# Kernel tuning notes

Hardware: AMD Instinct MI355X
Metric: run time of the kernel (lower is better)

## Reference

```python
import jax
import jax.numpy as jnp
from jax import lax
import numpy as np

D_MODEL = 1024
BATCH = 16
SEQ = 256
DEPTH = 4
DEC_BATCH = 4
DEC_SEQ = 2048
PAST_LEN = 256

GRID_W = 64
N_MIXERS = 3
N_POOL = len(range(0, DEPTH, N_MIXERS))
N_MLA = len(range(1, DEPTH, N_MIXERS))
N_NA = len(range(2, DEPTH, N_MIXERS))

POOL_WINDOWS = (2, 4, 8, 16)
POOL_GROUPS = len(POOL_WINDOWS)
POOL_GROUP_DIM = D_MODEL // POOL_GROUPS

MLA_HEADS = 8
QK_NOPE = 128
QK_ROPE = 64
V_HEAD = 128
Q_LORA = D_MODEL // 2
KV_LORA = D_MODEL // 4
MLA_WIDTH = MLA_HEADS * V_HEAD
MLA_SCALE = (QK_NOPE + QK_ROPE) ** -0.5

NA_HEADS = 16
NA_HEAD_DIM = 64
NA_WIDTH = NA_HEADS * NA_HEAD_DIM
NA_WIN_R = 8
NA_WIN_C = 16
NA_Q_COLS = 16
NA_K_COLS = 2 * NA_WIN_C
NA_SCALE = NA_HEAD_DIM ** -0.5

Q_BLOCK = 128
ROPE_BASE = 10000.0
LN_EPS = 1e-5
RMS_EPS = 1e-6
NEG_INF = -1e30
DEEPNORM_ALPHA = (2 * DEPTH) ** 0.25
DEEPNORM_BETA = (8 * DEPTH) ** -0.25


def layer_norm(x, g, b):
    xf = x.astype(jnp.float32)
    mu = jnp.mean(xf, -1, keepdims=True)
    var = jnp.mean(jnp.square(xf - mu), -1, keepdims=True)
    return ((xf - mu) * lax.rsqrt(var + LN_EPS) * g + b).astype(x.dtype)


def rms_norm(x, g):
    xf = x.astype(jnp.float32)
    return (xf * lax.rsqrt(jnp.mean(xf * xf, -1, keepdims=True) + RMS_EPS) * g).astype(x.dtype)


def adaln(cond, w, b):
    m = jax.nn.silu(cond) @ w + b
    return jnp.split(m[:, None, :], 3, axis=-1)


def axial_rope(x):
    L, dr = x.shape[1], x.shape[-1]
    nf = dr // 4
    inv = ROPE_BASE ** (-jnp.arange(nf, dtype=jnp.float32) / nf)
    t = jnp.arange(L)
    pos = jnp.stack([t // GRID_W, t % GRID_W], -1).astype(jnp.float32)
    ang = pos[:, :, None] * inv
    shape = (1, L) + (1,) * (x.ndim - 3) + (2, nf)
    cos = jnp.cos(ang).reshape(shape)
    sin = jnp.sin(ang).reshape(shape)
    xs = x.astype(jnp.float32).reshape(x.shape[:-1] + (2, 2 * nf))
    x1, x2 = jnp.split(xs, 2, axis=-1)
    out = jnp.concatenate([x1 * cos - x2 * sin, x1 * sin + x2 * cos], -1)
    return out.reshape(x.shape).astype(x.dtype)


def blocked_attention(q, k, v, scale):
    B, Lq, H, dk = q.shape
    nb = Lq // Q_BLOCK
    qb = q.reshape(B, nb, Q_BLOCK, H, dk).transpose(1, 0, 2, 3, 4)

    def one_block(qblk):
        s = jnp.einsum('bqhd,bkhd->bhqk', qblk, k).astype(jnp.float32) * scale
        p = jax.nn.softmax(s, axis=-1)
        return jnp.einsum('bhqk,bkhd->bqhd', p.astype(v.dtype), v)

    o = lax.map(one_block, qb)
    return o.transpose(1, 0, 2, 3, 4).reshape(B, Lq, H, v.shape[-1])


def pool_branch(h, w_in, w_grp, scale, w_out):
    u, z = jnp.split(h @ w_in, 2, axis=-1)
    B, L, _ = u.shape
    ug = u.reshape(B, L, POOL_GROUPS, POOL_GROUP_DIM).astype(jnp.float32)
    csum = jnp.concatenate([jnp.zeros_like(ug[:, :1]), jnp.cumsum(ug, axis=1)], axis=1)
    t = jnp.arange(L)[:, None]
    w = jnp.array(POOL_WINDOWS)[None, :]
    lo = jnp.clip(t - w // 2, 0, L)
    hi = jnp.clip(t + w - w // 2, 0, L)
    gi = jnp.arange(POOL_GROUPS)[None, :]
    win_sum = csum[:, hi, gi] - csum[:, lo, gi]
    cnt = (hi - lo).astype(jnp.float32)[None, :, :, None]
    mixed = (win_sum / cnt - ug).astype(h.dtype)
    mixed = jnp.einsum('blgc,gcd->blgd', mixed, w_grp).reshape(B, L, D_MODEL) * scale
    return (mixed * jax.nn.silu(z)) @ w_out


def mla_inputs(h, w_in, q_norm, w_uq, kv_norm):
    B, L, _ = h.shape
    cq, ckv, kr, z = jnp.split(h @ w_in, [Q_LORA, Q_LORA + KV_LORA, Q_LORA + KV_LORA + QK_ROPE], axis=-1)
    q = (rms_norm(cq, q_norm) @ w_uq).reshape(B, L, MLA_HEADS, QK_NOPE + QK_ROPE)
    return q, rms_norm(ckv, kv_norm), kr, z


def mla_keys_values(ckv, kr, w_ukv):
    B, L, _ = ckv.shape
    kv = (ckv @ w_ukv).reshape(B, L, MLA_HEADS, QK_NOPE + V_HEAD)
    k_nope, v = jnp.split(kv, [QK_NOPE], axis=-1)
    k = jnp.concatenate([k_nope, jnp.broadcast_to(kr[:, :, None, :], (B, L, MLA_HEADS, QK_ROPE))], axis=-1)
    return k, v


def mla_context(h, w_in, q_norm, w_uq, kv_norm, w_ukv, w_out):
    B, L, _ = h.shape
    q, ckv, kr, z = mla_inputs(h, w_in, q_norm, w_uq, kv_norm)
    k, v = mla_keys_values(ckv, kr, w_ukv)
    o = blocked_attention(q, k, v, MLA_SCALE)
    y = (o.reshape(B, L, MLA_WIDTH) * jax.nn.silu(z)) @ w_out
    return y, ckv, kr


def mla_latent(h, ckv_ctx, kr_ctx, w_in, q_norm, w_uq, kv_norm, w_ukv, w_out):
    B, L, _ = h.shape
    q, ckv, kr, z = mla_inputs(h, w_in, q_norm, w_uq, kv_norm)
    q = jnp.concatenate([q[..., :QK_NOPE], axial_rope(q[..., QK_NOPE:])], axis=-1)
    k_ctx, v_ctx = mla_keys_values(ckv_ctx, kr_ctx, w_ukv)
    k_lat, v_lat = mla_keys_values(ckv, axial_rope(kr), w_ukv)
    k = jnp.concatenate([k_ctx, k_lat], axis=1)
    v = jnp.concatenate([v_ctx, v_lat], axis=1)
    o = blocked_attention(q, k, v, MLA_SCALE)
    return (o.reshape(B, L, MLA_WIDTH) * jax.nn.silu(z)) @ w_out


def na_inputs(h, w_in):
    B, L, _ = h.shape
    q, k, v, z = jnp.split(h @ w_in, 4, axis=-1)
    shp = (B, L, NA_HEADS, NA_HEAD_DIM)
    return q.reshape(shp), k.reshape(shp), v.reshape(shp), z


def na_context(h, w_in, w_out):
    B, L, _ = h.shape
    q, k, v, z = na_inputs(h, w_in)
    o = blocked_attention(q, k, v, NA_SCALE)
    y = (o.reshape(B, L, NA_WIDTH) * jax.nn.silu(z)) @ w_out
    return y, k, v


def neighbourhood_attention(q, k, v, k_ctx, v_ctx, rpb):
    B, L, H, dh = q.shape
    rows = L // GRID_W
    kr = min(NA_WIN_R, rows)
    ncb = GRID_W // NA_Q_COLS
    qcols = np.arange(GRID_W).reshape(ncb, NA_Q_COLS)
    cstart = np.clip(qcols - NA_WIN_C // 2, 0, GRID_W - NA_WIN_C)
    bstart = np.clip(np.arange(ncb) * NA_Q_COLS - NA_WIN_C // 2, 0, GRID_W - NA_K_COLS)
    kcols = bstart[:, None] + np.arange(NA_K_COLS)
    col_valid = (kcols[:, None, :] >= cstart[:, :, None]) & (kcols[:, None, :] < cstart[:, :, None] + NA_WIN_C)
    dc_idx = np.clip(kcols[:, None, :] - qcols[:, :, None] + NA_WIN_C - 1, 0, 2 * NA_WIN_C - 2)
    qg = q.reshape(B, rows, GRID_W, H, dh).transpose(1, 0, 2, 3, 4)
    kg = k.reshape(B, rows, GRID_W, H, dh)
    vg = v.reshape(B, rows, GRID_W, H, dh)
    n_loc = kr * NA_K_COLS

    def row_block(args):
        r, q_r = args
        rs = jnp.clip(r - kr // 2, 0, rows - kr)
        kb = lax.dynamic_slice_in_dim(kg, rs, kr, axis=1)[:, :, kcols]
        vb = lax.dynamic_slice_in_dim(vg, rs, kr, axis=1)[:, :, kcols]
        qb = q_r.reshape(B, ncb, NA_Q_COLS, H, dh)
        s_loc = jnp.einsum('bjqhd,bajkhd->bhjqak', qb, kb).astype(jnp.float32) * NA_SCALE
        dr_idx = rs + jnp.arange(kr) - r + NA_WIN_R - 1
        bias = rpb[:, dr_idx[:, None, None, None], dc_idx[None]]
        s_loc = s_loc + bias.transpose(0, 2, 3, 1, 4)[None].astype(jnp.float32)
        s_loc = jnp.where(col_valid[None, None, :, :, None, :], s_loc, NEG_INF)
        s_loc = s_loc.reshape(B, H, ncb, NA_Q_COLS, n_loc)
        s_ctx = jnp.einsum('bjqhd,bchd->bhjqc', qb, k_ctx).astype(jnp.float32) * NA_SCALE
        p = jax.nn.softmax(jnp.concatenate([s_loc, s_ctx], axis=-1), axis=-1).astype(v.dtype)
        p_loc = p[..., :n_loc].reshape(B, H, ncb, NA_Q_COLS, kr, NA_K_COLS)
        o = jnp.einsum('bhjqak,bajkhd->bjqhd', p_loc, vb) + jnp.einsum('bhjqc,bchd->bjqhd', p[..., n_loc:], v_ctx)
        return o.reshape(B, GRID_W, H, dh)

    o = lax.map(row_block, (jnp.arange(rows), qg))
    return o.transpose(1, 0, 2, 3, 4).reshape(B, L, H * dh)


def na_latent(h, k_ctx, v_ctx, w_in, rpb, w_out):
    q, k, v, z = na_inputs(h, w_in)
    o = neighbourhood_attention(q, k, v, k_ctx, v_ctx, rpb)
    return (o * jax.nn.silu(z)) @ w_out


def setup_inputs(seed: int = 0) -> dict:
    key = jax.random.key(seed)
    ks = jax.random.split(key, 25)
    f32 = jnp.float32
    nrm = lambda k, shape, s=1.0: jax.random.normal(k, shape, f32) * s
    D = D_MODEL
    return {
        'x_prompt': nrm(ks[0], (BATCH, SEQ, D)),
        'x_sample': nrm(ks[1], (DEC_BATCH, DEC_SEQ, D)),
        'cache_mla_ckv': nrm(ks[2], (DEC_BATCH, N_MLA, PAST_LEN, KV_LORA)),
        'cache_mla_krope': nrm(ks[3], (DEC_BATCH, N_MLA, PAST_LEN, QK_ROPE)),
        'cache_na_k': nrm(ks[4], (DEC_BATCH, N_NA, PAST_LEN, NA_HEADS, NA_HEAD_DIM)),
        'cache_na_v': nrm(ks[5], (DEC_BATCH, N_NA, PAST_LEN, NA_HEADS, NA_HEAD_DIM)),
        'c': nrm(ks[6], (DEC_BATCH, D)),
        'c_ctx': nrm(ks[7], (D,)),
        'ada_w': nrm(ks[8], (DEPTH, D, 3 * D), 0.5 * D ** -0.5),
        'ada_b': nrm(ks[9], (DEPTH, 3 * D), 0.02),
        'ln_g': 1.0 + nrm(ks[10], (DEPTH, D), 0.02),
        'ln_b': nrm(ks[11], (DEPTH, D), 0.02),
        'pool_w_in': nrm(ks[12], (N_POOL, D, 2 * D), D ** -0.5),
        'pool_w_grp': nrm(ks[13], (N_POOL, POOL_GROUPS, POOL_GROUP_DIM, POOL_GROUP_DIM), POOL_GROUP_DIM ** -0.5),
        'pool_scale': 1.0 + nrm(ks[14], (N_POOL, D), 0.02),
        'pool_w_out': nrm(ks[15], (N_POOL, D, D), DEEPNORM_BETA * D ** -0.5),
        'mla_w_in': nrm(ks[16], (N_MLA, D, Q_LORA + KV_LORA + QK_ROPE + MLA_WIDTH), D ** -0.5),
        'mla_q_norm': 1.0 + nrm(ks[17], (N_MLA, Q_LORA), 0.02),
        'mla_w_uq': nrm(ks[18], (N_MLA, Q_LORA, MLA_HEADS * (QK_NOPE + QK_ROPE)), Q_LORA ** -0.5),
        'mla_kv_norm': 1.0 + nrm(ks[19], (N_MLA, KV_LORA), 0.02),
        'mla_w_ukv': nrm(ks[20], (N_MLA, KV_LORA, MLA_HEADS * (QK_NOPE + V_HEAD)), KV_LORA ** -0.5),
        'mla_w_out': nrm(ks[21], (N_MLA, MLA_WIDTH, D), DEEPNORM_BETA * MLA_WIDTH ** -0.5),
        'na_w_in': nrm(ks[22], (N_NA, D, 4 * NA_WIDTH), D ** -0.5),
        'na_rpb': nrm(ks[23], (N_NA, NA_HEADS, 2 * NA_WIN_R - 1, 2 * NA_WIN_C - 1), 0.1),
        'na_w_out': nrm(ks[24], (N_NA, NA_WIDTH, D), DEEPNORM_BETA * NA_WIDTH ** -0.5),
    }


def reference(x_prompt, x_sample, cache_mla_ckv, cache_mla_krope, cache_na_k, cache_na_v, c, c_ctx,
              ada_w, ada_b, ln_g, ln_b, pool_w_in, pool_w_grp, pool_scale, pool_w_out,
              mla_w_in, mla_q_norm, mla_w_uq, mla_kv_norm, mla_w_ukv, mla_w_out,
              na_w_in, na_rpb, na_w_out):
    yp = x_prompt
    ys = x_sample
# ... rest of the reference not shown
```

## Files before the change

kernel.hip:

```cpp
#include <hip/hip_runtime.h>
#include <hip/hip_cooperative_groups.h>
#include <stdint.h>
#include <string.h>
#include <stdio.h>
namespace cg = cooperative_groups;

#ifndef MULTI_LAUNCH
#define MULTI_LAUNCH 0
#endif

typedef __attribute__((ext_vector_type(8))) short bf16x8;
typedef __attribute__((ext_vector_type(4))) float f32x4;
typedef __attribute__((ext_vector_type(16))) float f32x16;
typedef __attribute__((ext_vector_type(4))) uint32_t u32x4;
typedef unsigned short u16;
#define DI __device__ __forceinline__
#define MFMA32(a, b, c) __builtin_amdgcn_mfma_f32_32x32x16_bf16((a), (b), (c), 0, 0, 0)
#define MFMA16(a, b, c) __builtin_amdgcn_mfma_f32_16x16x32_bf16((a), (b), (c), 0, 0, 0)

constexpr int TC = 4096, TL = 8192, T = 12288;
constexpr int KVR = 4096 + 4 * 2304;
constexpr float LOG2E = 1.4426950408889634f;
constexpr float ALPHA = 1.681792830507429f;
constexpr float MLA_QS = 0.07216878364870323f * LOG2E;
constexpr float NA_QS = 0.125f * LOG2E;
constexpr int SMEM_BYTES = 81920;
constexpr int NPHASE = 22;

constexpr size_t OUT_YS = 4194304, OUT_CKV = 12582912, OUT_KR = 13631488, OUT_NAK = 13893632, OUT_NAV = 18087936;

struct MatDesc { const float* src; u16* dst; int K, Nsrc, Ndst, tile0; };

struct Params {
  const float *x_prompt, *x_sample, *cache_ckv, *cache_kr, *cache_nak, *cache_nav, *c, *c_ctx, *ada_w, *ada_b, *ln_g, *ln_b;
  const float *pool_scale, *mla_q_norm, *mla_kv_norm, *na_rpb;
  float* out;
  float* mod;
  u16 *H, *SZ;
  u16 *Wpin, *Wgrp, *Wpout, *Wmin, *Wuq, *Wukv, *Wmout, *Wnin, *Wnout;
  u16 *U, *MIX, *PM;
  float* RAW; u16 *AO, *CQN, *CKVN, *KR, *Q, *KN, *VT;
  u16 *NQ, *NK, *NVT, *NAO;
  unsigned* bar;
  MatDesc mats[18];
  int nmat_tiles; int pad0;
};

DI float bf2f(u16 v) { return __uint_as_float(((uint32_t)v) << 16); }
DI u16 f2bf(float x) { uint32_t u = __float_as_uint(x); u += 0x7fffu + ((u >> 16) & 1u); return (u16)(u >> 16); }
DI uint32_t pk2(float a, float b) { return (uint32_t)f2bf(a) | ((uint32_t)f2bf(b) << 16); }
DI float silu(float v) { return v / (1.f + __expf(-v)); }
DI int cond_of(int t) { return t < TC ? 0 : 1 + ((t - TC) >> 11); }
DI int kvrow_of(int t) { return t < TC ? t : TC + ((t - TC) >> 11) * 2304 + 256 + ((t - TC) & 2047); }
DI int perm16(int key) { const int k = key & 15; return (key & ~15) | (k & 3) | ((k >> 1) & 4) | ((k << 1) & 8); }
DI float wave_sum(float v) {
#pragma unroll
  for (int o = 32; o >= 1; o >>= 1) v += __shfl_xor(v, o);
  return v;
}

#define XB_TMO      128
#define XB_XCNT(j)  (256  + 64 * (j))
#define XB_XSUB(j)  (1280 + 64 * (j))
#define XB_XGEN(j)  (2304 + 64 * (j))
#define XB_TOP      3328
#define XB_TOPGEN   3392
#define XCD_BAR_WORDS 3456
#define XB_SPIN_CAP (1u << 22)
#define LAS __attribute__((address_space(3)))
DI unsigned xb_ld(unsigned* p) { return __hip_atomic_load(p, __ATOMIC_RELAXED, __HIP_MEMORY_SCOPE_AGENT); }
DI unsigned xb_add(unsigned* p, unsigned v) { return __hip_atomic_fetch_add(p, v, __ATOMIC_RELAXED, __HIP_MEMORY_SCOPE_AGENT); }
DI unsigned xb_xcc_id() { return (unsigned)__builtin_amdgcn_s_getreg((3 << 11) | 20) & 0xFu; }
#define XB_SPIN(cond, bar) do { unsigned _sp = 0; while (cond) { __builtin_amdgcn_s_sleep(1); \
    if ((++_sp & 255u) == 0u) { if (xb_ld(&(bar)[XB_TMO])) break; if (_sp > XB_SPIN_CAP) { atomicAdd(&(bar)[XB_TMO], 1u); break; } } } } while (0)
struct XcdBarrier { unsigned* bar; unsigned x; unsigned nloc, nx; };
DI XcdBarrier xcd_barrier_post(unsigned* bar) {
  XcdBarrier b; b.bar = bar; b.x = xb_xcc_id(); b.nloc = 0u; b.nx = 0u;
  if (threadIdx.x == 0) (void)xb_add(&bar[XB_XCNT(b.x)], 1u);
  return b;
}
DI void xcd_barrier_complete(unsigned* bar, unsigned x, unsigned& nloc, unsigned& nx) {
  const unsigned G = gridDim.x * gridDim.y * gridDim.z;
  unsigned sum, cnt, mine, sp = 0u;
  for (;;) {
    sum = 0u; cnt = 0u; mine = 0u;
#pragma unroll
    for (unsigned j = 0; j < 16; ++j) { const unsigned c = xb_ld(&bar[XB_XCNT(j)]); sum += c; cnt += (c > 0u) ? 1u : 0u; mine = (j == x) ? c : mine; }
    if (sum == G) break;
    __builtin_amdgcn_s_sleep(1);
    if ((++sp & 255u) == 0u) { if (xb_ld(&bar[XB_TMO])) break; if (sp > XB_SPIN_CAP) { atomicAdd(&bar[XB_TMO], 1u); break; } }
  }
  nloc = mine > 0u ? mine : 1u; nx = cnt > 0u ? cnt : 1u;
}
DI void xcd_barrier(XcdBarrier& b) {
  asm volatile("s_waitcnt vmcnt(0)" ::: "memory");
  __syncthreads();
  unsigned nloc = b.nloc, nx = b.nx;
  if (threadIdx.x == 0) {
    unsigned* bar = b.bar;
    __builtin_amdgcn_s_waitcnt(0);
    if (nloc == 0u) { xcd_barrier_complete(bar, b.x, nloc, nx); }
    const unsigned old = xb_add(&bar[XB_XSUB(b.x)], 1u);
    const unsigned gen = old / nloc;
    if (old + 1u == (gen + 1u) * nloc) {
      __builtin_amdgcn_fence(__ATOMIC_RELEASE, "agent");
      asm volatile("s_waitcnt vmcnt(0)" ::: "memory");
      const unsigned og = xb_add(&bar[XB_TOP], 1u);
      const unsigned tg = og / nx;
      if (og + 1u == (tg + 1u) * nx) xb_add(&bar[XB_TOPGEN], 1u);
      else XB_SPIN(xb_ld(&bar[XB_TOPGEN]) == tg, bar);
      __builtin_amdgcn_fence(__ATOMIC_ACQUIRE, "agent");
      xb_add(&bar[XB_XGEN(b.x)], 1u);
      asm volatile("s_waitcnt vmcnt(0)" ::: "memory");
    } else {
      XB_SPIN(xb_ld(&bar[XB_XGEN(b.x)]) == gen, bar);
      __builtin_amdgcn_fence(__ATOMIC_ACQUIRE, "agent");
      asm volatile("s_waitcnt vmcnt(0)" ::: "memory");
    }
  }
  if (threadIdx.x < 64) { b.nloc = __builtin_amdgcn_readfirstlane(nloc); b.nx = __builtin_amdgcn_readfirstlane(nx); }
  __syncthreads();
}

template <int MI, class Epi>
DI void gemm_tile(const u16* __restrict__ A, int lda, const u16* __restrict__ Bt, int ldb, int K, int m0, int n0, int nout_off,
                  char* smem, const Epi& epi) {
  constexpr int BM = 64 * MI, ASTG = BM * 128;
  const int tid = threadIdx.x, lane = tid & 63, wid = tid >> 6;
  const int wm = wid >> 1, wn = wid & 1, l31 = lane & 31, lh = lane >> 5;
  char* As = smem;
  char* Bs = smem + 2 * ASTG;
  const int srow = tid >> 3;
  const int scc = ((tid & 7) ^ ((tid >> 4) & 7)) * 8;
// ... 204 lines not shown
    } else {
      size_t base; int Lk, key;
      if (m < TC) { base = (size_t)(m >> 8) * (8 * 128 * 256); Lk = 256; key = m & 255; }
      else { const int r2 = m - TC; const int b = r2 / 2304; key = r2 - b * 2304; Lk = 2304; base = (size_t)16 * 8 * 128 * 256 + (size_t)b * (8 * 128 * 2304); }
      u16* vp = VT + base + (size_t)(head * 128 + off - 128) * Lk + perm16(key);
#pragma unroll
      for (int g = 0; g < 4; g++)
#pragma unroll
        for (int e = 0; e < 4; e++) vp[(size_t)(8 * g + 4 * lh + e) * Lk] = f2bf(a[4 * g + e]);
    }
  }
};
struct EpiNaG1 {
  u16 *NQ, *NK, *NVT, *SZ; float *st_k, *st_v;
  DI void operator()(int m, int nb, int lh, const f32x16& a) const {
    if (nb < 1024) {
#pragma unroll
      for (int g = 0; g < 4; g++) {
        uint2 v; v.x = pk2(a[4 * g] * NA_QS, a[4 * g + 1] * NA_QS); v.y = pk2(a[4 * g + 2] * NA_QS, a[4 * g + 3] * NA_QS);
        *(uint2*)(NQ + (size_t)m * 1024 + nb + 8 * g + 4 * lh) = v;
      }
    } else if (nb < 2048) {
      const size_t kr = (size_t)kvrow_of(m) * 1024 + (nb - 1024);
#pragma unroll
      for (int g = 0; g < 4; g++) {
        uint2 v; v.x = pk2(a[4 * g], a[4 * g + 1]); v.y = pk2(a[4 * g + 2], a[4 * g + 3]);
        *(uint2*)(NK + kr + 8 * g + 4 * lh) = v;
        if (m < TC) { float4 r; r.x = a[4 * g]; r.y = a[4 * g + 1]; r.z = a[4 * g + 2]; r.w = a[4 * g + 3];
          *(float4*)(st_k + (size_t)m * 1024 + (nb - 1024) + 8 * g + 4 * lh) = r; }
      }
    } else if (nb < 3072) {
      const int c0 = nb - 2048;
      size_t base; int Lk, key;
      if (m < TC) { base = (size_t)(m >> 8) * (1024 * 256); Lk = 256; key = perm16(m & 255); }
      else { const int b = (m - TC) >> 11; key = 256 + ((m - TC) & 2047); Lk = 2304; base = (size_t)16 * 1024 * 256 + (size_t)b * (1024 * 2304); }
      u16* vp = NVT + base + (size_t)c0 * Lk + key;
#pragma unroll
      for (int g = 0; g < 4; g++) {
#pragma unroll
        for (int e = 0; e < 4; e++) vp[(size_t)(8 * g + 4 * lh + e) * Lk] = f2bf(a[4 * g + e]);
        if (m < TC) { float4 r; r.x = a[4 * g]; r.y = a[4 * g + 1]; r.z = a[4 * g + 2]; r.w = a[4 * g + 3];
          *(float4*)(st_v + (size_t)m * 1024 + c0 + 8 * g + 4 * lh) = r; }
      }
    } else {
#pragma unroll
      for (int g = 0; g < 4; g++) {
        uint2 v; v.x = pk2(silu(a[4 * g]), silu(a[4 * g + 1])); v.y = pk2(silu(a[4 * g + 2]), silu(a[4 * g + 3]));
        *(uint2*)(SZ + (size_t)m * 1024 + (nb - 3072) + 8 * g + 4 * lh) = v;
      }
    }
  }
};

template <int NSA, int NSB, int NDT>
DI void attn_dense_wave(const u16* __restrict__ qrow, const u16* __restrict__ kA, int kAstride, const u16* __restrict__ kB,
                        const u16* __restrict__ vt, int Lk, int nkeys, const u16* __restrict__ szrow, u16* __restrict__ orow) {
  const int lane = threadIdx.x & 63, l31 = lane & 31, lh = lane >> 5;
  bf16x8 qf[NSA + NSB];
#pragma unroll
  for (int s = 0; s < NSA + NSB; s++) qf[s] = *(const bf16x8*)(qrow + s * 16 + lh * 8);
  f32x16 o[NDT];
#pragma unroll
  for (int d = 0; d < NDT; d++)
#pragma unroll
    for (int r = 0; r < 16; r++) o[d][r] = 0.f;
  float m = -1e30f, l = 0.f;
  for (int k0 = 0; k0 < nkeys; k0 += 32) {
    f32x16 sa;
#pragma unroll
    for (int r = 0; r < 16; r++) sa[r] = 0.f;
    const u16* kp = kA + (size_t)(k0 + l31) * kAstride + lh * 8;
#pragma unroll
    for (int s = 0; s < NSA; s++) sa = MFMA32(*(const bf16x8*)(kp + s * 16), qf[s], sa);
    if (NSB > 0) {
      const u16* kp2 = kB + (size_t)(k0 + l31) * 64 + lh * 8;
#pragma unroll
      for (int s = 0; s < NSB; s++) sa = MFMA32(*(const bf16x8*)(kp2 + s * 16), qf[NSA + s], sa);
    }
    float mx = sa[0];
#pragma unroll
    for (int r = 1; r < 16; r++) mx = fmaxf(mx, sa[r]);
    mx = fmaxf(mx, __shfl_xor(mx, 32));
    const float mn = fmaxf(m, mx);
    const float alpha = exp2f(m - mn);
    m = mn;
    float ps = 0.f;
#pragma unroll
    for (int r = 0; r < 16; r++) { sa[r] = exp2f(sa[r] - mn); ps += sa[r]; }
    l = l * alpha + ps;
#pragma unroll
    for (int d = 0; d < NDT; d++)
#pragma unroll
      for (int r = 0; r < 16; r++) o[d][r] *= alpha;
#pragma unroll
    for (int sp = 0; sp < 2; sp++) {
      u32x4 pw;
      pw[0] = pk2(sa[8 * sp + 0], sa[8 * sp + 1]); pw[1] = pk2(sa[8 * sp + 2], sa[8 * sp + 3]);
      pw[2] = pk2(sa[8 * sp + 4], sa[8 * sp + 5]); pw[3] = pk2(sa[8 * sp + 6], sa[8 * sp + 7]);
      const bf16x8 pf = __builtin_bit_cast(bf16x8, pw);
#pragma unroll
      for (int d = 0; d < NDT; d++) {
        const u16* vp = vt + (size_t)(d * 32 + l31) * Lk + k0 + 16 * sp + 4 * lh;
        const uint2 lo = *(const uint2*)vp, hi = *(const uint2*)(vp + 8);
        u32x4 vw; vw[0] = lo.x; vw[1] = lo.y; vw[2] = hi.x; vw[3] = hi.y;
        o[d] = MFMA32(__builtin_bit_cast(bf16x8, vw), pf, o[d]);
      }
    }
  }
  l += __shfl_xor(l, 32);
  const float inv = 1.f / l;
#pragma unroll
  for (int d = 0; d < NDT; d++)
#pragma unroll
    for (int g = 0; g < 4; g++) {
      const int d0 = d * 32 + 8 * g + 4 * lh;
      const uint2 z = *(const uint2*)(szrow + d0);
      uint2 v;
      v.x = pk2(o[d][4 * g] * inv * bf2f((u16)(z.x & 0xffff)), o[d][4 * g + 1] * inv * bf2f((u16)(z.x >> 16)));
      v.y = pk2(o[d][4 * g + 2] * inv * bf2f((u16)(z.y & 0xffff)), o[d][4 * g + 3] * inv * bf2f((u16)(z.y >> 16)));
      *(uint2*)(orow + d0) = v;
    }
}


template <int NSA, int NSB, int NDT>
DI void attn_dense_block(char* smem, const u16* __restrict__ qrow, const u16* __restrict__ kA, int kAstride, const u16* __restrict__ kB,
                         const u16* __restrict__ vt, int Lk, int nkeys, const u16* __restrict__ szrow, u16* __restrict__ orow) {
  constexpr int NS = NSA + NSB, DK = 16 * NS, KST = DK + 8, DV = 32 * NDT, VST = 72;
  constexpr int CA = NSA * 2, CB = NSB * 2;
  constexpr int NLA = 64 * CA / 256, NLB = 64 * CB / 256, NLV = DV * 8 / 256;
  const int tid = threadIdx.x, lane = tid & 63, l31 = lane & 31, lh = lane >> 5;
  u16* Ks = (u16*)smem;
  u16* Vs = Ks + 64 * KST;
  u32x4 ra[NLA], rb[NLB > 0 ? NLB : 1], rv[NLV];
  bf16x8 qf[NS];
#pragma unroll
  for (int s = 0; s < NS; s++) qf[s] = *(const bf16x8*)(qrow + s * 16 + lh * 8);
  f32x16 o[NDT];
#pragma unroll
  for (int d = 0; d < NDT; d++)
#pragma unroll
    for (int r = 0; r < 16; r++) o[d][r] = 0.f;
  float m = -1e30f, l = 0.f;

    {
#pragma unroll
      for (int i = 0; i < NLA; i++) { const int c = tid + 256 * i; const int row = c / CA, cc = c % CA;
        ra[i] = *(const u32x4*)(kA + (size_t)((0) + row) * kAstride + cc * 8); }
      if constexpr (NLB > 0) {
#pragma unroll
        for (int i = 0; i < NLB; i++) { const int c = tid + 256 * i; const int row = c / CB, cc = c % CB;
          rb[i] = *(const u32x4*)(kB + (size_t)((0) + row) * 64 + cc * 8); }
      }
#pragma unroll
      for (int i = 0; i < NLV; i++) { const int c = tid + 256 * i; const int row = c >> 3, cc = c & 7;
        rv[i] = *(const u32x4*)(vt + (size_t)row * Lk + (0) + cc * 8); }
    }
  __syncthreads();
    {
#pragma unroll
      for (int i = 0; i < NLA; i++) { const int c = tid + 256 * i; const int row = c / CA, cc = c % CA;
        *(u32x4*)(Ks + row * KST + cc * 8) = ra[i]; }
      if constexpr (NLB > 0) {
#pragma unroll
        for (int i = 0; i < NLB; i++) { const int c = tid + 256 * i; const int row = c / CB, cc = c % CB;
          *(u32x4*)(Ks + row * KST + NSA * 16 + cc * 8) = rb[i]; }
      }
#pragma unroll
      for (int i = 0; i < NLV; i++) { const int c = tid + 256 * i; const int row = c >> 3, cc = c & 7;
        *(u32x4*)(Vs + row * VST + cc * 8) = rv[i]; }
    }
  __syncthreads();
  for (int k0 = 0; k0 < nkeys; k0 += 64) {
    const bool more = (k0 + 64) < nkeys;
    const int kn = more ? k0 + 64 : k0;
    {
#pragma unroll
      for (int i = 0; i < NLA; i++) { const int c = tid + 256 * i; const int row = c / CA, cc = c % CA;
        ra[i] = *(const u32x4*)(kA + (size_t)(kn + row) * kAstride + cc * 8); }
      if constexpr (NLB > 0) {
#pragma unroll
        for (int i = 0; i < NLB; i++) { const int c = tid + 256 * i; const int row = c / CB, cc = c % CB;
          rb[i] = *(const u32x4*)(kB + (size_t)(kn + row) * 64 + cc * 8); }
      }
#pragma unroll
      for (int i = 0; i < NLV; i++) { const int c = tid + 256 * i; const int row = c >> 3, cc = c & 7;
        rv[i] = *(const u32x4*)(vt + (size_t)row * Lk + kn + cc * 8); }
    }
#pragma unroll 1
    for (int hh = 0; hh < 2; hh++) {
      f32x16 s0;
#pragma unroll
      for (int r = 0; r < 16; r++) s0[r] = 0.f;
      const u16* kp = Ks + (hh * 32 + l31) * KST + lh * 8;
#pragma unroll
      for (int s = 0; s < NS; s++) {
        s0 = MFMA32(*(const bf16x8*)(kp + s * 16), qf[s], s0);
        if ((s & 3) == 3 && s + 1 < NS) __builtin_amdgcn_sched_barrier(0);
      }
      float mx = s0[0];
#pragma unroll
      for (int r = 1; r < 16; r++) mx = fmaxf(mx, s0[r]);
      mx = fmaxf(mx, __shfl_xor(mx, 32));
      if (__any(mx > m + 8.f)) {
        const float mn = fmaxf(m, mx);
        const float alpha = exp2f(m - mn);
        m = mn;
        l *= alpha;
#pragma unroll
        for (int d = 0; d < NDT; d++)
#pragma unroll
          for (int r = 0; r < 16; r++) o[d][r] *= alpha;
      }
      float ps = 0.f;
#pragma unroll
      for (int r = 0; r < 16; r++) { s0[r] = exp2f(s0[r] - m); ps += s0[r]; }
      l += ps;
      const u16* vp = Vs + l31 * VST + hh * 32 + lh * 8;
#pragma unroll
      for (int sp = 0; sp < 2; sp++) {
        u32x4 pw;
        pw[0] = pk2(s0[8 * sp + 0], s0[8 * sp + 1]); pw[1] = pk2(s0[8 * sp + 2], s0[8 * sp + 3]);
        pw[2] = pk2(s0[8 * sp + 4], s0[8 * sp + 5]); pw[3] = pk2(s0[8 * sp + 6], s0[8 * sp + 7]);
        const bf16x8 pf = __builtin_bit_cast(bf16x8, pw);
#pragma unroll
        for (int d = 0; d < NDT; d++) o[d] = MFMA32(*(const bf16x8*)(vp + d * 32 * VST + sp * 16), pf, o[d]);
      }
    }
    __syncthreads();
    if (more)
    {
#pragma unroll
      for (int i = 0; i < NLA; i++) { const int c = tid + 256 * i; const int row = c / CA, cc = c % CA;
        *(u32x4*)(Ks + row * KST + cc * 8) = ra[i]; }
      if constexpr (NLB > 0) {
#pragma unroll
        for (int i = 0; i < NLB; i++) { const int c = tid + 256 * i; const int row = c / CB, cc = c % CB;
          *(u32x4*)(Ks + row * KST + NSA * 16 + cc * 8) = rb[i]; }
      }
#pragma unroll
      for (int i = 0; i < NLV; i++) { const int c = tid + 256 * i; const int row = c >> 3, cc = c & 7;
        *(u32x4*)(Vs + row * VST + cc * 8) = rv[i]; }
    }
    __syncthreads();
  }
  l += __shfl_xor(l, 32);
  const float inv = 1.f / l;
#pragma unroll
  for (int d = 0; d < NDT; d++)
#pragma unroll
    for (int g = 0; g < 4; g++) {
      const int d0 = d * 32 + 8 * g + 4 * lh;
      const uint2 z = *(const uint2*)(szrow + d0);
      uint2 v;
      v.x = pk2(o[d][4 * g] * inv * bf2f((u16)(z.x & 0xffff)), o[d][4 * g + 1] * inv * bf2f((u16)(z.x >> 16)));
      v.y = pk2(o[d][4 * g + 2] * inv * bf2f((u16)(z.y & 0xffff)), o[d][4 * g + 3] * inv * bf2f((u16)(z.y >> 16)));
      *(uint2*)(orow + d0) = v;
    }
}

DI void attn_na_wave(const Params& p, int b, int h, int r, int j) {
  const int lane = threadIdx.x & 63, l15 = lane & 15, q4 = lane >> 4;
  const int t = TC + b * 2048 + r * 64 + j * 16 + l15;
  const u16* qrow = p.NQ + (size_t)t * 1024 + h * 64;
  const bf16x8 qf0 = *(const bf16x8*)(qrow + q4 * 8);
  const bf16x8 qf1 = *(const bf16x8*)(qrow + 32 + q4 * 8);
  const int rs = min(max(r - 4, 0), 24);
  const int bstart = min(max(j * 16 - 8, 0), 32);
  const int c = j * 16 + l15;
  const int cstart = min(max(c - 8, 0), 48);
  const u16* kb = p.NK + (size_t)(TC + b * 2304) * 1024 + h * 64;
  const u16* vb = p.NVT + (size_t)16 * 1024 * 256 + (size_t)b * (1024 * 2304) + (size_t)(h * 64) * 2304;
  const float* rp = p.na_rpb + h * 465;
  f32x4 o[4];
#pragma unroll
  for (int d = 0; d < 4; d++) { o[d][0] = 0.f; o[d][1] = 0.f; o[d][2] = 0.f; o[d][3] = 0.f; }
  float m = -1e30f, l = 0.f;
  const int krow0 = 8 * (l15 >> 2) + (l15 & 3);
  for (int cg4 = 0; cg4 < 4; cg4++) {
    bf16x8 kf[4][4];
    bf16x8 vf[4][4];
#pragma unroll
    for (int c4 = 0; c4 < 4; c4++) {
      const int ch = cg4 * 4 + c4;
      const int key0 = ch < 8 ? ch * 32 : 256 + (rs + ch - 8) * 64 + bstart;
      const u16* kp = kb + (size_t)(key0 + krow0) * 1024 + q4 * 8;
      kf[c4][0] = *(const bf16x8*)(kp);
      kf[c4][1] = *(const bf16x8*)(kp + 32);
      kf[c4][2] = *(const bf16x8*)(kp + 4 * 1024);
      kf[c4][3] = *(const bf16x8*)(kp + 4 * 1024 + 32);
#pragma unroll
      for (int d = 0; d < 4; d++) vf[c4][d] = *(const bf16x8*)(vb + (size_t)(d * 16 + l15) * 2304 + key0 + q4 * 8);
    }
#pragma unroll
    for (int c4 = 0; c4 < 4; c4++) {
      const int ch = cg4 * 4 + c4;
      f32x4 s0 = {0.f, 0.f, 0.f, 0.f}, s1 = {0.f, 0.f, 0.f, 0.f};
      s0 = MFMA16(kf[c4][0], qf0, s0);
      s0 = MFMA16(kf[c4][1], qf1, s0);
      s1 = MFMA16(kf[c4][2], qf0, s1);
      s1 = MFMA16(kf[c4][3], qf1, s1);
      if (cg4 >= 2) {
        const int dr = rs + (ch - 8) - r + 7;
#pragma unroll
        for (int i = 0; i < 4; i++) {
          const int kc0 = bstart + q4 * 8 + i, kc1 = kc0 + 4;
          const bool v0 = (kc0 >= cstart) && (kc0 < cstart + 16);
          const bool v1 = (kc1 >= cstart) && (kc1 < cstart + 16);
          const int dc0 = min(max(kc0 - c + 15, 0), 30), dc1 = min(max(kc1 - c + 15, 0), 30);
          const float b0 = rp[dr * 31 + dc0] * LOG2E, b1 = rp[dr * 31 + dc1] * LOG2E;
          s0[i] = v0 ? s0[i] + b0 : -1e30f;
          s1[i] = v1 ? s1[i] + b1 : -1e30f;
        }
      }
      float mx = fmaxf(fmaxf(fmaxf(s0[0], s0[1]), fmaxf(s0[2], s0[3])), fmaxf(fmaxf(s1[0], s1[1]), fmaxf(s1[2], s1[3])));
      mx = fmaxf(mx, __shfl_xor(mx, 16));
      mx = fmaxf(mx, __shfl_xor(mx, 32));
      const float mn = fmaxf(m, mx);
      const float alpha = exp2f(m - mn);
      m = mn;
      float ps = 0.f;
#pragma unroll
      for (int i = 0; i < 4; i++) { s0[i] = exp2f(s0[i] - mn); s1[i] = exp2f(s1[i] - mn); ps += s0[i] + s1[i]; }
      l = l * alpha + ps;
      u32x4 pw; pw[0] = pk2(s0[0], s0[1]); pw[1] = pk2(s0[2], s0[3]); pw[2] = pk2(s1[0], s1[1]); pw[3] = pk2(s1[2], s1[3]);
      const bf16x8 pf = __builtin_bit_cast(bf16x8, pw);
#pragma unroll
      for (int d = 0; d < 4; d++) {
        o[d][0] *= alpha; o[d][1] *= alpha; o[d][2] *= alpha; o[d][3] *= alpha;
        o[d] = MFMA16(vf[c4][d], pf, o[d]);
      }
    }
  }
  l += __shfl_xor(l, 16);
  l += __shfl_xor(l, 32);
  const float inv = 1.f / l;
  const u16* szrow = p.SZ + (size_t)t * 1024 + h * 64;
  u16* orow = p.NAO + (size_t)t * 1024 + h * 64;
#pragma unroll
  for (int d = 0; d < 4; d++) {
    const int d0 = d * 16 + q4 * 4;
    const uint2 z = *(const uint2*)(szrow + d0);
    uint2 v;
    v.x = pk2(o[d][0] * inv * bf2f((u16)(z.x & 0xffff)), o[d][1] * inv * bf2f((u16)(z.x >> 16)));
    v.y = pk2(o[d][2] * inv * bf2f((u16)(z.y & 0xffff)), o[d][3] * inv * bf2f((u16)(z.y >> 16)));
    *(uint2*)(orow + d0) = v;
  }
}


DI void attn_na_block(const Params& p, char* smem, int b, int h, int rpair) {
  constexpr int ST = 72;
  const int tid = threadIdx.x, lane = tid & 63, j = tid >> 6, l31 = lane & 31, lh = lane >> 5;
  u16* Kt = (u16*)smem;
  u16* Vt = Kt + 2 * 64 * ST;
  float* bl = (float*)(Vt + 2 * 64 * ST);
  const int r0 = rpair * 2;
  const int qr = r0 + (l31 >> 4), c = j * 16 + (l31 & 15);
  const int t = TC + b * 2048 + qr * 64 + c;
  const int rsq = min(max(qr - 4, 0), 24);
  const int rs0 = min(max(r0 - 4, 0), 24);
  const int nrows = min(max(r0 + 1 - 4, 0), 24) + 8 - rs0;
  const int ntile = 4 + nrows;
  const int bstart = min(max(j * 16 - 8, 0), 32);
  const int cstart = min(max(c - 8, 0), 48);
  const u16* kb = p.NK + (size_t)(TC + b * 2304) * 1024 + h * 64;
  const u16* vb = p.NVT + (size_t)16 * 1024 * 256 + (size_t)b * (1024 * 2304) + (size_t)(h * 64) * 2304;
  const u16* qrow = p.NQ + (size_t)t * 1024 + h * 64;
  bf16x8 qf[4];
#pragma unroll
  for (int s = 0; s < 4; s++) qf[s] = *(const bf16x8*)(qrow + s * 16 + lh * 8);
  f32x16 o[2];
#pragma unroll
  for (int d = 0; d < 2; d++)
#pragma unroll
    for (int r = 0; r < 16; r++) o[d][r] = 0.f;
  float m = -1e30f, l = 0.f;
  const int r16 = l31 & 15;
  const int kap = (l31 & 16) + (r16 & 3) + 4 * ((r16 >> 3) & 1) + 8 * ((r16 >> 2) & 1);
  const int srow = tid >> 3, scc = (tid & 7) * 8;
  u32x4 ra[2], rv[2];
  __syncthreads();
  for (int i = tid; i < 465; i += 256) bl[i] = p.na_rpb[h * 465 + i] * LOG2E;
#pragma unroll
  for (int i = 0; i < 2; i++) {
    ra[i] = *(const u32x4*)(kb + (size_t)(srow + 32 * i) * 1024 + scc);
    rv[i] = *(const u32x4*)(vb + (size_t)(srow + 32 * i) * 2304 + scc);
  }
#pragma unroll
  for (int i = 0; i < 2; i++) {
    *(u32x4*)(Kt + (srow + 32 * i) * ST + scc) = ra[i];
    *(u32x4*)(Vt + (srow + 32 * i) * ST + scc) = rv[i];
  }
  __syncthreads();
  for (int tl = 0; tl < ntile; tl++) {
    const int buf = tl & 1;
    const int tn = (tl + 1 < ntile) ? tl + 1 : tl;
    const int keyn = tn < 4 ? tn * 64 : 256 + (rs0 + tn - 4) * 64;
#pragma unroll
    for (int i = 0; i < 2; i++) {
      ra[i] = *(const u32x4*)(kb + (size_t)(keyn + srow + 32 * i) * 1024 + scc);
      rv[i] = *(const u32x4*)(vb + (size_t)(srow + 32 * i) * 2304 + keyn + scc);
    }
    const u16* Kc = Kt + buf * 64 * ST;
    const u16* Vc = Vt + buf * 64 * ST;
    const bool local = tl >= 4;
    const int gr = rs0 + tl - 4;
    const int nh = local ? 1 : 2;
    for (int hh = 0; hh < nh; hh++) {
      const int koff = local ? bstart : hh * 32;
      f32x16 s0;
#pragma unroll
      for (int r = 0; r < 16; r++) s0[r] = 0.f;
      const u16* kp = Kc + (koff + kap) * ST + lh * 8;
#pragma unroll
      for (int s = 0; s < 4; s++) s0 = MFMA32(*(const bf16x8*)(kp + s * 16), qf[s], s0);
      if (local) {
        const bool rowvalid = (gr >= rsq) && (gr < rsq + 8);
        const int dr = min(max(gr - qr + 7, 0), 14);
#pragma unroll
        for (int i = 0; i < 16; i++) {
          const int kcol = bstart + 16 * (i >> 3) + 8 * lh + (i & 7);
          const bool valid = rowvalid && (kcol >= cstart) && (kcol < cstart + 16);
          const int dc = min(max(kcol - c + 15, 0), 30);
          s0[i] = valid ? s0[i] + bl[dr * 31 + dc] : -1e30f;
        }
      }
      float mx = s0[0];
#pragma unroll
      for (int r = 1; r < 16; r++) mx = fmaxf(mx, s0[r]);
      mx = fmaxf(mx, __shfl_xor(mx, 32));
      if (__any(mx > m + 8.f)) {
        const float mn = fmaxf(m, mx);
        const float alpha = exp2f(m - mn);
        m = mn;
        l *= alpha;
#pragma unroll
        for (int d = 0; d < 2; d++)
#pragma unroll
          for (int r = 0; r < 16; r++) o[d][r] *= alpha;
      }
      float ps = 0.f;
#pragma unroll
      for (int r = 0; r < 16; r++) { s0[r] = exp2f(s0[r] - m); ps += s0[r]; }
      l += ps;
      const u16* vp = Vc + l31 * ST + koff + lh * 8;
#pragma unroll
      for (int sp = 0; sp < 2; sp++) {
        u32x4 pw;
        pw[0] = pk2(s0[8 * sp + 0], s0[8 * sp + 1]); pw[1] = pk2(s0[8 * sp + 2], s0[8 * sp + 3]);
        pw[2] = pk2(s0[8 * sp + 4], s0[8 * sp + 5]); pw[3] = pk2(s0[8 * sp + 6], s0[8 * sp + 7]);
        const bf16x8 pf = __builtin_bit_cast(bf16x8, pw);
#pragma unroll
        for (int d = 0; d < 2; d++) o[d] = MFMA32(*(const bf16x8*)(vp + d * 32 * ST + sp * 16), pf, o[d]);
      }
    }
    if (tl + 1 < ntile) {
#pragma unroll
      for (int i = 0; i < 2; i++) {
        *(u32x4*)(Kt + (buf ^ 1) * 64 * ST + (srow + 32 * i) * ST + scc) = ra[i];
        *(u32x4*)(Vt + (buf ^ 1) * 64 * ST + (srow + 32 * i) * ST + scc) = rv[i];
      }
    }
    __syncthreads();
  }
  l += __shfl_xor(l, 32);
  const float inv = 1.f / l;
  const u16* szrow = p.SZ + (size_t)t * 1024 + h * 64;
  u16* orow = p.NAO + (size_t)t * 1024 + h * 64;
#pragma unroll
  for (int d = 0; d < 2; d++)
#pragma unroll
    for (int g = 0; g < 4; g++) {
      const int d0 = d * 32 + 8 * g + 4 * lh;
      const uint2 z = *(const uint2*)(szrow + d0);
      uint2 v;
      v.x = pk2(o[d][4 * g] * inv * bf2f((u16)(z.x & 0xffff)), o[d][4 * g + 1] * inv * bf2f((u16)(z.x >> 16)));
      v.y = pk2(o[d][4 * g + 2] * inv * bf2f((u16)(z.y & 0xffff)), o[d][4 * g + 3] * inv * bf2f((u16)(z.y >> 16)));
      *(uint2*)(orow + d0) = v;
    }
}

DI void ph_prep(const Params& p, char* smem) {
  const int tid = threadIdx.x;
  const int ntr = p.nmat_tiles;
  const int ntot = ntr + 192;
  for (int tile = blockIdx.x; tile < ntot; tile += gridDim.x) {
    __syncthreads();
    if (tile < ntr) {
      int mi = 0;
      for (int i = 1; i < 18; i++) if (tile >= p.mats[i].tile0) mi = i;
      const float* src = p.mats[mi].src; u16* dst = p.mats[mi].dst;
      const int K = p.mats[mi].K, Nsrc = p.mats[mi].Nsrc, Ndst = p.mats[mi].Ndst;
      const int lt = tile - p.mats[mi].tile0;
      const int ntn = Ndst >> 6;
      const int kt = lt / ntn, nt = lt - kt * ntn;
      float* ts = (float*)smem;
#pragma unroll
      for (int i = 0; i < 4; i++) {
        const int k = i * 16 + (tid >> 4), n4 = (tid & 15) * 4, n = nt * 64 + n4;
        float4 v = {0.f, 0.f, 0.f, 0.f};
        if (n < Nsrc) v = *(const float4*)(src + (size_t)(kt * 64 + k) * Nsrc + n);
        ts[k * 65 + n4] = v.x; ts[k * 65 + n4 + 1] = v.y; ts[k * 65 + n4 + 2] = v.z; ts[k * 65 + n4 + 3] = v.w;
      }
      __syncthreads();
      const int n = tid >> 2, kc = (tid & 3) * 16;
      uint32_t w[8];
#pragma unroll
      for (int e = 0; e < 8; e++) w[e] = pk2(ts[(kc + 2 * e) * 65 + n], ts[(kc + 2 * e + 1) * 65 + n]);
      u16* dp = dst + (size_t)(nt * 64 + n) * K + kt * 64 + kc;
      uint4 v0; v0.x = w[0]; v0.y = w[1]; v0.z = w[2]; v0.w = w[3];
      uint4 v1; v1.x = w[4]; v1.y = w[5]; v1.z = w[6]; v1.w = w[7];
      *(uint4*)dp = v0; *(uint4*)(dp + 8) = v1;
    } else {
      const int at = tile - ntr;
      const int layer = at / 48, c0 = (at - layer * 48) * 64;
      float* sc = (float*)smem;
      float* red = sc + 5 * 1024;
      for (int i = tid; i < 5 * 1024; i += 256) {
        const int n = i >> 10, k = i & 1023;
        const float v = (n == 0) ? p.c_ctx[k] : p.c[(n - 1) * 1024 + k];
        sc[i] = silu(v);
      }
      __syncthreads();
      const int c4 = (tid & 15) * 4, kg = tid >> 4;
      float acc[5][4];
#pragma unroll
// ... 426 lines not shown
```

Measured before the change: 1.238 ms.

## Double-buffer dense attention K/V via direct global-to-LDS loads with swizzle

Rewrites the dense attention block's K/V staging. It now issues global_load_lds direct-to-shared loads into XOR-swizzled, double-buffered stages, so the next tile's loads overlap the current tile's MFMAs and the register round trip goes away. It also switches float-to-bf16 packing to the hardware convert instruction and replaces exp2f with the raw amdgcn exp2 intrinsic in the softmax loops. The cost is more LDS per block and reliance on the swizzle and wait counts being correct; the raw exp2 also drops denormal handling.

```diff
diff --git a/kernel.hip b/kernel.hip
--- a/kernel.hip
+++ b/kernel.hip
@@ -47,8 +47,10 @@
 };
 
 DI float bf2f(u16 v) { return __uint_as_float(((uint32_t)v) << 16); }
-DI u16 f2bf(float x) { uint32_t u = __float_as_uint(x); u += 0x7fffu + ((u >> 16) & 1u); return (u16)(u >> 16); }
-DI uint32_t pk2(float a, float b) { return (uint32_t)f2bf(a) | ((uint32_t)f2bf(b) << 16); }
+typedef __attribute__((ext_vector_type(2))) float f32x2;
+typedef __attribute__((ext_vector_type(2))) __bf16 bf16x2_t;
+DI uint32_t pk2(float a, float b) { f32x2 v = {a, b}; return __builtin_bit_cast(uint32_t, __builtin_convertvector(v, bf16x2_t)); }
+DI u16 f2bf(float x) { return (u16)(pk2(x, x) & 0xffffu); }
 DI float silu(float v) { return v / (1.f + __expf(-v)); }
 DI int cond_of(int t) { return t < TC ? 0 : 1 + ((t - TC) >> 11); }
 DI int kvrow_of(int t) { return t < TC ? t : TC + ((t - TC) >> 11) * 2304 + 256 + ((t - TC) & 2047); }
@@ -419,7 +421,7 @@
     for (int r = 1; r < 16; r++) mx = fmaxf(mx, sa[r]);
     mx = fmaxf(mx, __shfl_xor(mx, 32));
     const float mn = fmaxf(m, mx);
-    const float alpha = exp2f(m - mn);
+    const float alpha = __builtin_amdgcn_exp2f(m - mn);
     m = mn;
     float ps = 0.f;
 #pragma unroll
@@ -463,13 +465,17 @@
 template <int NSA, int NSB, int NDT>
 DI void attn_dense_block(char* smem, const u16* __restrict__ qrow, const u16* __restrict__ kA, int kAstride, const u16* __restrict__ kB,
                          const u16* __restrict__ vt, int Lk, int nkeys, const u16* __restrict__ szrow, u16* __restrict__ orow) {
-  constexpr int NS = NSA + NSB, DK = 16 * NS, KST = DK + 8, DV = 32 * NDT, VST = 72;
-  constexpr int CA = NSA * 2, CB = NSB * 2;
-  constexpr int NLA = 64 * CA / 256, NLB = 64 * CB / 256, NLV = DV * 8 / 256;
-  const int tid = threadIdx.x, lane = tid & 63, l31 = lane & 31, lh = lane >> 5;
-  u16* Ks = (u16*)smem;
-  u16* Vs = Ks + 64 * KST;
-  u32x4 ra[NLA], rb[NLB > 0 ? NLB : 1], rv[NLV];
+  constexpr int NS = NSA + NSB, DV = 32 * NDT, CA = NSA * 2;
+  constexpr int KN_B = 64 * CA * 16, KR_B = (NSB > 0) ? 64 * 128 : 0, V_B = DV * 128, STG = KN_B + KR_B + V_B;
+  constexpr int NLA = 64 * CA / 256, NLB = (NSB > 0) ? 2 : 0, NLV = DV * 8 / 256;
+  const int tid = threadIdx.x, lane = tid & 63, wid = tid >> 6, l31 = lane & 31, lh = lane >> 5;
+  const int arow = (CA == 16) ? (tid >> 4) : (tid >> 3);
+  const int acc_ = (CA == 16) ? ((tid & 15) ^ ((tid >> 4) & 15)) : ((tid & 7) ^ ((tid >> 4) & 7));
+  const int brow = tid >> 3, bcc = (tid & 7) ^ ((tid >> 4) & 7);
+  const u16* ka_src = kA + (size_t)arow * kAstride + acc_ * 8;
+  const u16* kb_src = (NSB > 0) ? (kB + (size_t)brow * 64 + bcc * 8) : kA;
+  const u16* v_src = vt + (size_t)brow * Lk + bcc * 8;
+  LAS char* wbase = (LAS char*)(smem + wid * 1024);
   bf16x8 qf[NS];
 #pragma unroll
   for (int s = 0; s < NS; s++) qf[s] = *(const bf16x8*)(qrow + s * 16 + lh * 8);
@@ -479,61 +485,51 @@
 #pragma unroll
     for (int r = 0; r < 16; r++) o[d][r] = 0.f;
   float m = -1e30f, l = 0.f;
-
-    {
-#pragma unroll
-      for (int i = 0; i < NLA; i++) { const int c = tid + 256 * i; const int row = c / CA, cc = c % CA;
-        ra[i] = *(const u32x4*)(kA + (size_t)((0) + row) * kAstride + cc * 8); }
-      if constexpr (NLB > 0) {
-#pragma unroll
-        for (int i = 0; i < NLB; i++) { const int c = tid + 256 * i; const int row = c / CB, cc = c % CB;
-          rb[i] = *(const u32x4*)(kB + (size_t)((0) + row) * 64 + cc * 8); }
-      }
-#pragma unroll
-      for (int i = 0; i < NLV; i++) { const int c = tid + 256 * i; const int row = c >> 3, cc = c & 7;
-        rv[i] = *(const u32x4*)(vt + (size_t)row * Lk + (0) + cc * 8); }
-    }
+  const int swA = (CA == 16) ? (l31 & 15) : ((l31 >> 1) & 7);
+  const int swB = (l31 >> 1) & 7;
+
   __syncthreads();
-    {
-#pragma unroll
-      for (int i = 0; i < NLA; i++) { const int c = tid + 256 * i; const int row = c / CA, cc = c % CA;
-        *(u32x4*)(Ks + row * KST + cc * 8) = ra[i]; }
-      if constexpr (NLB > 0) {
-#pragma unroll
-        for (int i = 0; i < NLB; i++) { const int c = tid + 256 * i; const int row = c / CB, cc = c % CB;
-          *(u32x4*)(Ks + row * KST + NSA * 16 + cc * 8) = rb[i]; }
-      }
-#pragma unroll
-      for (int i = 0; i < NLV; i++) { const int c = tid + 256 * i; const int row = c >> 3, cc = c & 7;
-        *(u32x4*)(Vs + row * VST + cc * 8) = rv[i]; }
-    }
+#pragma unroll
+  for (int i = 0; i < NLA; i++)
+    __builtin_amdgcn_global_load_lds((const void*)(ka_src + (size_t)(i * (256 / CA)) * kAstride), (LAS void*)(wbase + i * 4096), 16, 0, 0);
+#pragma unroll
+  for (int i = 0; i < NLB; i++)
+    __builtin_amdgcn_global_load_lds((const void*)(kb_src + (size_t)(32 * i) * 64), (LAS void*)(wbase + KN_B + i * 4096), 16, 0, 0);
+#pragma unroll
+  for (int i = 0; i < NLV; i++)
+    __builtin_amdgcn_global_load_lds((const void*)(v_src + (size_t)(32 * i) * Lk), (LAS void*)(wbase + KN_B + KR_B + i * 4096), 16, 0, 0);
+  asm volatile("s_waitcnt vmcnt(0)" ::: "memory");
   __syncthreads();
-  for (int k0 = 0; k0 < nkeys; k0 += 64) {
-    const bool more = (k0 + 64) < nkeys;
-    const int kn = more ? k0 + 64 : k0;
-    {
-#pragma unroll
-      for (int i = 0; i < NLA; i++) { const int c = tid + 256 * i; const int row = c / CA, cc = c % CA;
-        ra[i] = *(const u32x4*)(kA + (size_t)(kn + row) * kAstride + cc * 8); }
-      if constexpr (NLB > 0) {
-#pragma unroll
-        for (int i = 0; i < NLB; i++) { const int c = tid + 256 * i; const int row = c / CB, cc = c % CB;
-          rb[i] = *(const u32x4*)(kB + (size_t)(kn + row) * 64 + cc * 8); }
-      }
-#pragma unroll
-      for (int i = 0; i < NLV; i++) { const int c = tid + 256 * i; const int row = c >> 3, cc = c & 7;
-        rv[i] = *(const u32x4*)(vt + (size_t)row * Lk + kn + cc * 8); }
-    }
+  int st = 0;
+  for (int k0 = 0; k0 < nkeys; k0 += 64, st ^= 1) {
+    if (k0 + 64 < nkeys) {
+      const int kn = k0 + 64;
+      LAS char* wb = wbase + (st ^ 1) * STG;
+#pragma unroll
+      for (int i = 0; i < NLA; i++)
+        __builtin_amdgcn_global_load_lds((const void*)(ka_src + (size_t)(kn + i * (256 / CA)) * kAstride), (LAS void*)(wb + i * 4096), 16, 0, 0);
+#pragma unroll
+      for (int i = 0; i < NLB; i++)
+        __builtin_amdgcn_global_load_lds((const void*)(kb_src + (size_t)(kn + 32 * i) * 64), (LAS void*)(wb + KN_B + i * 4096), 16, 0, 0);
+#pragma unroll
+      for (int i = 0; i < NLV; i++)
+        __builtin_amdgcn_global_load_lds((const void*)(v_src + (size_t)(32 * i) * Lk + kn), (LAS void*)(wb + KN_B + KR_B + i * 4096), 16, 0, 0);
+    }
+    const char* Kn = smem + st * STG;
+    const char* Kr = Kn + KN_B;
+    const char* Vs = Kr + KR_B;
 #pragma unroll 1
     for (int hh = 0; hh < 2; hh++) {
       f32x16 s0;
 #pragma unroll
       for (int r = 0; r < 16; r++) s0[r] = 0.f;
-      const u16* kp = Ks + (hh * 32 + l31) * KST + lh * 8;
-#pragma unroll
-      for (int s = 0; s < NS; s++) {
-        s0 = MFMA32(*(const bf16x8*)(kp + s * 16), qf[s], s0);
-        if ((s & 3) == 3 && s + 1 < NS) __builtin_amdgcn_sched_barrier(0);
+      const char* kpa = Kn + (hh * 32 + l31) * (CA * 16);
+#pragma unroll
+      for (int s = 0; s < NSA; s++) s0 = MFMA32(*(const bf16x8*)(kpa + (((2 * s + lh) ^ swA) << 4)), qf[s], s0);
+      if constexpr (NSB > 0) {
+        const char* kpb = Kr + (hh * 32 + l31) * 128;
+#pragma unroll
+        for (int s = 0; s < NSB; s++) s0 = MFMA32(*(const bf16x8*)(kpb + (((2 * s + lh) ^ swB) << 4)), qf[NSA + s], s0);
       }
       float mx = s0[0];
 #pragma unroll
@@ -541,7 +537,7 @@
       mx = fmaxf(mx, __shfl_xor(mx, 32));
       if (__any(mx > m + 8.f)) {
         const float mn = fmaxf(m, mx);
-        const float alpha = exp2f(m - mn);
+        const float alpha = __builtin_amdgcn_exp2f(m - mn);
         m = mn;
         l *= alpha;
 #pragma unroll
@@ -551,34 +547,21 @@
       }
       float ps = 0.f;
 #pragma unroll
-      for (int r = 0; r < 16; r++) { s0[r] = exp2f(s0[r] - m); ps += s0[r]; }
+      for (int r = 0; r < 16; r++) { s0[r] = __builtin_amdgcn_exp2f(s0[r] - m); ps += s0[r]; }
       l += ps;
-      const u16* vp = Vs + l31 * VST + hh * 32 + lh * 8;
+      const char* vp = Vs + l31 * 128;
 #pragma unroll
       for (int sp = 0; sp < 2; sp++) {
         u32x4 pw;
         pw[0] = pk2(s0[8 * sp + 0], s0[8 * sp + 1]); pw[1] = pk2(s0[8 * sp + 2], s0[8 * sp + 3]);
         pw[2] = pk2(s0[8 * sp + 4], s0[8 * sp + 5]); pw[3] = pk2(s0[8 * sp + 6], s0[8 * sp + 7]);
         const bf16x8 pf = __builtin_bit_cast(bf16x8, pw);
-#pragma unroll
-        for (int d = 0; d < NDT; d++) o[d] = MFMA32(*(const bf16x8*)(vp + d * 32 * VST + sp * 16), pf, o[d]);
-      }
-    }
-    __syncthreads();
-    if (more)
-    {
-#pragma unroll
-      for (int i = 0; i < NLA; i++) { const int c = tid + 256 * i; const int row = c / CA, cc = c % CA;
-        *(u32x4*)(Ks + row * KST + cc * 8) = ra[i]; }
-      if constexpr (NLB > 0) {
-#pragma unroll
-        for (int i = 0; i < NLB; i++) { const int c = tid + 256 * i; const int row = c / CB, cc = c % CB;
-          *(u32x4*)(Ks + row * KST + NSA * 16 + cc * 8) = rb[i]; }
-      }
-#pragma unroll
-      for (int i = 0; i < NLV; i++) { const int c = tid + 256 * i; const int row = c >> 3, cc = c & 7;
-        *(u32x4*)(Vs + row * VST + cc * 8) = rv[i]; }
-    }
+        const int vo = ((hh * 4 + sp * 2 + lh) ^ swB) << 4;
+#pragma unroll
+        for (int d = 0; d < NDT; d++) o[d] = MFMA32(*(const bf16x8*)(vp + d * 32 * 128 + vo), pf, o[d]);
+      }
+    }
+    asm volatile("s_waitcnt vmcnt(0)" ::: "memory");
     __syncthreads();
   }
   l += __shfl_xor(l, 32);
@@ -654,7 +637,7 @@
       mx = fmaxf(mx, __shfl_xor(mx, 16));
       mx = fmaxf(mx, __shfl_xor(mx, 32));
       const float mn = fmaxf(m, mx);
-      const float alpha = exp2f(m - mn);
+      const float alpha = __builtin_amdgcn_exp2f(m - mn);
       m = mn;
       float ps = 0.f;
 #pragma unroll
@@ -769,7 +752,7 @@
       mx = fmaxf(mx, __shfl_xor(mx, 32));
       if (__any(mx > m + 8.f)) {
         const float mn = fmaxf(m, mx);
-        const float alpha = exp2f(m - mn);
+        const float alpha = __builtin_amdgcn_exp2f(m - mn);
         m = mn;
         l *= alpha;
 #pragma unroll
@@ -779,7 +762,7 @@
       }
       float ps = 0.f;
 #pragma unroll
-      for (int r = 0; r < 16; r++) { s0[r] = exp2f(s0[r] - m); ps += s0[r]; }
+      for (int r = 0; r < 16; r++) { s0[r] = __builtin_amdgcn_exp2f(s0[r] - m); ps += s0[r]; }
       l += ps;
       const u16* vp = Vc + l31 * ST + koff + lh * 8;
 #pragma unroll
```

Result: faster. 1.177 ms (-4.9%).
